# Kernel optimization log

Measured on AMD Instinct MI355X. Metric: run time of the kernel, lower is better.

## Reference

```python
"""Two-layer interleaved hybrid decoder trunk (causal).

Layer i uses token mixer (i mod 2):
  layer 0: multi-scale causal pooling mixer (PoolFormer style, windows 2/4/8/16 over four channel groups)
  layer 1: differential attention (Diff-Transformer style) with ALiBi distance penalties
Each layer is wrapped by a macaron pair of half-step SwiGLU FFNs (Conformer style).
Every sub-layer uses DeepNorm post-normalisation: x <- LayerNorm(alpha * x + sublayer(x)).

Input  x: (BATCH, SEQ, D_MODEL) float32
Output  : (BATCH, SEQ, D_MODEL)
"""
import math
import jax, jax.numpy as jnp
from jax import lax

D_MODEL = 1024
BATCH = 8
SEQ = 8192
DEPTH = 2

N_MIXERS = 2
D_FF = 2816
FFN_RES = 0.5
POOL_WINDOWS = (2, 4, 8, 16)
POOL_GROUPS = len(POOL_WINDOWS)
POOL_GW = D_MODEL // POOL_GROUPS
N_HEADS = 8
HEAD_DIM = D_MODEL // (2 * N_HEADS)
V_DIM = 2 * HEAD_DIM
QK_W = N_HEADS * HEAD_DIM
QKV_W = 4 * QK_W + N_HEADS * V_DIM
ATTN_SCALE = HEAD_DIM ** -0.5
Q_BLOCK = 128
LN_EPS = 1e-5
RMS_EPS = 1e-5
DEEPNORM_ALPHA = (2.0 * DEPTH) ** 0.25
DEEPNORM_BETA = (8.0 * DEPTH) ** -0.25


def layer_norm(x, g, b):
    xf = x.astype(jnp.float32)
    mu = jnp.mean(xf, axis=-1, keepdims=True)
    var = jnp.mean(jnp.square(xf - mu), axis=-1, keepdims=True)
    y = (xf - mu) * lax.rsqrt(var + LN_EPS) * g.astype(jnp.float32) + b.astype(jnp.float32)
    return y.astype(x.dtype)


def deepnorm(x, y, g, b):
    return layer_norm(DEEPNORM_ALPHA * x + y, g, b)


def swiglu(x, w_in, w_out):
    gate, up = jnp.split(x @ w_in, 2, axis=-1)
    return (jax.nn.silu(gate) * up) @ w_out


def pool_mixer(x, w_pool, scale):
    """Causal multi-scale pooling: per group g, trailing mean over window w_g minus the token,
    then a per-group linear map and a per-channel scale. Cumulative-sum form."""
    B, S, D = x.shape
    xf = x.astype(jnp.float32)
    c = jnp.cumsum(xf, axis=1)
    pos = jnp.arange(S)
    outs = []
    for g, w in enumerate(POOL_WINDOWS):
        sl = slice(g * POOL_GW, (g + 1) * POOL_GW)
        cg = c[..., sl]
        shifted = jnp.pad(cg[:, :S - w], ((0, 0), (w, 0), (0, 0)))
        count = jnp.minimum(pos + 1, w).astype(jnp.float32)[None, :, None]
        d = ((cg - shifted) / count - xf[..., sl]).astype(x.dtype)
        outs.append(d @ w_pool[g])
    return jnp.concatenate(outs, axis=-1) * scale


def diff_attention(x, w_qkv, lam_q1, lam_k1, lam_q2, lam_k2, subln_g, w_o, lambda_init):
    """Causal differential attention with ALiBi on both softmax maps, swept in 128-query blocks."""
    B, S, _ = x.shape
    qkv = x @ w_qkv
    q1, q2, k1, k2, v = jnp.split(qkv, [QK_W, 2 * QK_W, 3 * QK_W, 4 * QK_W], axis=-1)

    def heads(t, d):
        return t.reshape(B, S, N_HEADS, d).transpose(0, 2, 1, 3)

    q1, q2, k1, k2 = (heads(t, HEAD_DIM) for t in (q1, q2, k1, k2))
    vf = heads(v, V_DIM).astype(jnp.float32)

    lam = (jnp.exp(jnp.sum(lam_q1.astype(jnp.float32) * lam_k1.astype(jnp.float32)))
           - jnp.exp(jnp.sum(lam_q2.astype(jnp.float32) * lam_k2.astype(jnp.float32)))
           + lambda_init)

    slopes = jnp.exp2(-8.0 * jnp.arange(1, N_HEADS + 1, dtype=jnp.float32) / N_HEADS)
    n_blocks = S // Q_BLOCK
    k_pos = jnp.arange(S)

    def to_blocks(t):
        return t.reshape(B, N_HEADS, n_blocks, Q_BLOCK, HEAD_DIM).transpose(2, 0, 1, 3, 4)

    def one_block(args):
        q1b, q2b, blk = args
        q_pos = blk * Q_BLOCK + jnp.arange(Q_BLOCK)
        dist = (q_pos[:, None] - k_pos[None, :]).astype(jnp.float32)
        causal = dist >= 0
        bias = -slopes[:, None, None] * dist

        def probs(qb, k):
            s = jnp.einsum('bhqd,bhkd->bhqk', qb, k).astype(jnp.float32) * ATTN_SCALE + bias
            return jax.nn.softmax(jnp.where(causal, s, -jnp.inf), axis=-1)

        a = probs(q1b, k1) - lam * probs(q2b, k2)
        return jnp.einsum('bhqk,bhke->bhqe', a, vf)

    o = lax.map(one_block, (to_blocks(q1), to_blocks(q2), jnp.arange(n_blocks)))
    o = o.transpose(1, 0, 3, 2, 4).reshape(B, S, N_HEADS, V_DIM)
    o = o * lax.rsqrt(jnp.mean(jnp.square(o), axis=-1, keepdims=True) + RMS_EPS)
    o = o * subln_g.astype(jnp.float32) * (1.0 - lambda_init)
    return o.reshape(B, S, N_HEADS * V_DIM).astype(x.dtype) @ w_o


def setup_inputs(seed: int = 0) -> dict:
    key = jax.random.key(seed)
    ks = iter(jax.random.split(key, 64))
    f32 = jnp.float32

    def nrm(shape, scale):
        return jax.random.normal(next(ks), shape, f32) * scale

    def gain(n):
        return 1.0 + 0.02 * jax.random.normal(next(ks), (n,), f32)

    def bias(n):
        return 0.02 * jax.random.normal(next(ks), (n,), f32)

    def ffn():
        return (nrm((D_MODEL, 2 * D_FF), D_MODEL ** -0.5),
                nrm((D_FF, D_MODEL), D_FF ** -0.5 * DEEPNORM_BETA))

    inp = {"x": jax.random.normal(next(ks), (BATCH, SEQ, D_MODEL), f32)}
    inp["l0_ffn1_w_in"], inp["l0_ffn1_w_out"] = ffn()
    inp["l0_ln1_g"], inp["l0_ln1_b"] = gain(D_MODEL), bias(D_MODEL)
    inp["l0_pool_w"] = nrm((POOL_GROUPS, POOL_GW, POOL_GW), POOL_GW ** -0.5 * DEEPNORM_BETA)
    inp["l0_pool_scale"] = gain(D_MODEL)
    inp["l0_ln2_g"], inp["l0_ln2_b"] = gain(D_MODEL), bias(D_MODEL)
    inp["l0_ffn2_w_in"], inp["l0_ffn2_w_out"] = ffn()
    inp["l0_ln3_g"], inp["l0_ln3_b"] = gain(D_MODEL), bias(D_MODEL)
    inp["l1_ffn1_w_in"], inp["l1_ffn1_w_out"] = ffn()
    inp["l1_ln1_g"], inp["l1_ln1_b"] = gain(D_MODEL), bias(D_MODEL)
    inp["l1_w_qkv"] = nrm((D_MODEL, QKV_W), D_MODEL ** -0.5)
    inp["l1_lam_q1"] = nrm((HEAD_DIM,), 0.1)
    inp["l1_lam_k1"] = nrm((HEAD_DIM,), 0.1)
    inp["l1_lam_q2"] = nrm((HEAD_DIM,), 0.1)
    inp["l1_lam_k2"] = nrm((HEAD_DIM,), 0.1)
    inp["l1_subln_g"] = gain(V_DIM)
    inp["l1_w_o"] = nrm((N_HEADS * V_DIM, D_MODEL), (N_HEADS * V_DIM) ** -0.5 * DEEPNORM_BETA)
    inp["l1_ln2_g"], inp["l1_ln2_b"] = gain(D_MODEL), bias(D_MODEL)
    inp["l1_ffn2_w_in"], inp["l1_ffn2_w_out"] = ffn()
    inp["l1_ln3_g"], inp["l1_ln3_b"] = gain(D_MODEL), bias(D_MODEL)
    return inp


def reference(x,
              l0_ffn1_w_in, l0_ffn1_w_out, l0_ln1_g, l0_ln1_b,
              l0_pool_w, l0_pool_scale, l0_ln2_g, l0_ln2_b,
              l0_ffn2_w_in, l0_ffn2_w_out, l0_ln3_g, l0_ln3_b,
              l1_ffn1_w_in, l1_ffn1_w_out, l1_ln1_g, l1_ln1_b,
              l1_w_qkv, l1_lam_q1, l1_lam_k1, l1_lam_q2, l1_lam_k2, l1_subln_g, l1_w_o,
              l1_ln2_g, l1_ln2_b,
              l1_ffn2_w_in, l1_ffn2_w_out, l1_ln3_g, l1_ln3_b):
    layers = [
        dict(ffn1=(l0_ffn1_w_in, l0_ffn1_w_out), ln1=(l0_ln1_g, l0_ln1_b),
             mix=(l0_pool_w, l0_pool_scale), ln2=(l0_ln2_g, l0_ln2_b),
             ffn2=(l0_ffn2_w_in, l0_ffn2_w_out), ln3=(l0_ln3_g, l0_ln3_b)),
        dict(ffn1=(l1_ffn1_w_in, l1_ffn1_w_out), ln1=(l1_ln1_g, l1_ln1_b),
             mix=(l1_w_qkv, l1_lam_q1, l1_lam_k1, l1_lam_q2, l1_lam_k2, l1_subln_g, l1_w_o),
             ln2=(l1_ln2_g, l1_ln2_b),
             ffn2=(l1_ffn2_w_in, l1_ffn2_w_out), ln3=(l1_ln3_g, l1_ln3_b)),
    ]
    for i in range(DEPTH):
        p = layers[i]
        x = deepnorm(x, FFN_RES * swiglu(x, *p["ffn1"]), *p["ln1"])
        if i % N_MIXERS == 0:
            y = pool_mixer(x, *p["mix"])
        else:
            lambda_init = 0.8 - 0.6 * math.exp(-0.3 * i)
            y = diff_attention(x, *p["mix"], lambda_init)
        x = deepnorm(x, y, *p["ln2"])
        x = deepnorm(x, FFN_RES * swiglu(x, *p["ffn2"]), *p["ln3"])
    return x
```

## Files before the change

### kernel.hip

```cpp
#include <hip/hip_runtime.h>
#include <hip/hip_cooperative_groups.h>
#include <cstdio>
#include <cstdint>
namespace cg = cooperative_groups;
namespace pg8 {
#define PG8_LAS __attribute__((address_space(3)))
typedef unsigned short bf16_t;
typedef short bf16x8 __attribute__((ext_vector_type(8)));
typedef float f32x4 __attribute__((ext_vector_type(4)));
typedef unsigned u32x4 __attribute__((ext_vector_type(4)));
constexpr int BM = 256, BK = 64, HALF = 128, HTB = HALF * BK * 2  , STAGE_BYTES = 8 * HTB, NXCD = 8, WGM = 8;

__host__ __device__ __forceinline__ int lds_byte(int r, int c) { const int st = (r >> 4) * 2 + (c >> 5), rr = r & 15, cc = c & 31, ob = rr * 64 + cc * 2; return st * 1024 + (ob ^ (((ob >> 9) & 1) << 5)); }
__host__ __device__ __forceinline__ void stage_rc(int b, int& R, int& C) { const int st = b / 1024, sb = b % 1024, swz = sb ^ (((sb >> 9) & 1) << 5); R = (st >> 1) * 16 + swz / 64; C = (st & 1) * 32 + (swz % 64) / 2; }
__host__ __device__ __forceinline__ int perm32(int rho) { const int n = rho >> 4, i = rho & 15; return 8 * (i >> 2) + 4 * n + (i & 3); }

struct Unit { int pm, pn; };
struct Gemm { const bf16_t* A; const bf16_t* Bt; int M, N, K, lda, ldb, apn; };

struct StaticOrder {
    int nM, nN, nwg, G, c, rev;
    __host__ __device__ void init(int M, int N, int G_, int c_, int rev_ = 0) { nM = M / BM; nN = N / BM; nwg = nM * nN; G = G_; c = c_; rev = rev_; }
    __host__ __device__ bool next(int i, Unit& u) const {
        const long L = (long)i * G + c; if (L >= nwg) return false;
// ... 293 lines not shown
  const bf16*Qw=Q+(rowbase+q0+wid*QBLK)*PQ;
  const bf16*Kh=K+(rowbase+(long)T0*KVBLK)*PQ,*Vh=V+(rowbase+(long)T0*KVBLK)*PQ;
  const unsigned lds0=(unsigned)(uintptr_t)shm;
  float*wsf=(float*)(shm+LDS_WS)+wid*64;
  const unsigned koff=(unsigned)(lane*PQ+wid*8)*2u, voff=(unsigned)((16*(wid&3)+(lane>>2))*PQ+(wid>>2)*32+(lane&3)*8)*2u;
  const unsigned kdst=lds0+LDS_K+wid*1024, vdst=lds0+LDS_V+wid*1024;
  #define DMA_K(t,slot) glds16s<0>(Kh+(long)(t)*KVBLK*PQ,koff,(unsigned)__builtin_amdgcn_readfirstlane(kdst+(slot)))
  #define DMA_V(t,slot) do{ glds16s<0>(Vh+(long)(t)*KVBLK*PQ,voff,(unsigned)__builtin_amdgcn_readfirstlane(vdst+2*(slot))); glds16s<0>(Vh+(long)(t)*KVBLK*PQ+64,voff,(unsigned)__builtin_amdgcn_readfirstlane(vdst+2*(slot)+8192)); }while(0)
  const int vb0=(int)(lds0+LDS_V)+((lane>>4)&1)*32+(lane&3)*8+(4*hi+((lane&15)>>2))*64;
  const char*Kbase=shm+LDS_K; bf16x8 kf[8];
  const lds_cptr shm3=(lds_cptr)shm; const lds_cptr kp0=shm3+LDS_K+hi*1024+r32*16; const lds_cptr vp0=shm3+LDS_V+((lane>>4)&1)*32+(lane&3)*8+(4*hi+((lane&15)>>2))*64;
  const int NT=(q0+QB)/KVBLK-T0;
  DMA_K(0,0);DMA_V(0,0);DMA_K(1,SLOTB);
  bf16x8 qr[4];
  #pragma unroll
  for(int d0=0;d0<4;++d0)qr[d0]=*reinterpret_cast<const bf16x8*>(&Qw[(long)r32*PQ+d0*16+hi*8]);
  typedef __attribute__((address_space(3))) bf16x8* lds_q8; const lds_q8 qpark=(lds_q8)((__attribute__((address_space(3))) char*)shm+LDS_OST+wid*8192+lane*16);
  #pragma unroll
  for(int d0=0;d0<4;++d0)qpark[d0*64]=qr[d0];
  #define QLD(d0) (qpark[(d0)*64])
  float mhat=0.f,l_reg=0.f;f32x16 o[4];o[0]=f32x16{};o[1]=f32x16{};o[2]=f32x16{};o[3]=f32x16{};const int qrel=wid*QBLK+r32;
  f32x16 negm;
  #pragma unroll
  for(int r=0;r<16;++r)negm[r]=sl*(float)(T0*KVBLK+crow(r,hi)-(q0+qrel));
  asm volatile("":"+v"(negm));
  #define CMASK(P0,P1,t) do{int jb_=(t)-(NT-4); if(jb_>=0)cmask(P0,P1,jb_,qrel,hi);}while(0)
  bool resc=false;
  #define START(P0,P1) do{ const float rm=rowmax(P0,P1); resc=false; \
    { const float dl=rm; mhat=fadd_s(mhat,dl); \
      _Pragma("unroll") for(int r=0;r<16;++r){P0[r]=fsub_s(P0[r],dl);P1[r]=fsub_s(P1[r],dl);} \
      { const float adj_=sl64-dl; _Pragma("unroll") for(int r=0;r<16;++r)negm[r]+=adj_; } asm volatile("":"+v"(negm)); } \
    _Pragma("unroll") for(int r=0;r<16;++r)P0[r]=__builtin_amdgcn_exp2f(P0[r]); }while(0)
  #define RESC() do{ if(resc){ asm volatile("s_waitcnt lgkmcnt(0)":::"memory"); \
      _Pragma("unroll") for(int d_=0;d_<4;++d_) _Pragma("unroll") for(int r=0;r<16;++r)o[d_][r]*=wsf[crow(r,hi)]; } }while(0)
  f32x16 pA0,pA1,pB0,pB1;
  int sl_prev=0,sl_cur=0,sl_next=SLOTB;
  #define ROT() do{sl_prev=sl_cur;sl_cur=sl_next;sl_next=(sl_next==(NSLOT-1)*SLOTB)?0:sl_next+SLOTB;}while(0)
  DMA_K(2,2*SLOTB);
  WAIT_BAR(3);
  qkt(pA0,pA1,Kbase,qr,negm,r32,hi);asm volatile("s_nop 15\n\ts_nop 7":"+v"(pA0),"+v"(pA1));
  _Pragma("unroll") for(int r=0;r<16;++r)pA1[r]+=sl32;
  CMASK(pA0,pA1,0);
  START(pA0,pA1);
  _Pragma("unroll") for(int r=0;r<16;++r)pA1[r]=__builtin_amdgcn_exp2f(pA1[r]);
  WAIT_BAR(0);
  DMA_K(3,0);DMA_V(1,SLOTB);
  ROT();
  kload8(kf,kp0+sl_cur);
  WAIT_BAR(3);
  s16x4 vlo[8],vhi[8]; u32x4 pw0,pw1,pw2,pw3;
  #define PKW(P,B) cvtpk_s(P[B],P[B+1])
  #define PAF(k) __builtin_bit_cast(bf16x8,pw##k)
  #define VFR(i) (bf16x8){vlo[i][0],vlo[i][1],vlo[i][2],vlo[i][3],vhi[i][0],vhi[i][1],vhi[i][2],vhi[i][3]}
  #define PIN(x) asm volatile("":"+v"(x))
  #define MX3(a,b,c) __builtin_fmaxf(__builtin_fmaxf((a),(b)),(c))
  #define GAPA(MF,A0,A1,A2,A3,W0,W1,PW) do{ MF; sacc+=A0; sacc+=A1; sacc+=A2; sacc+=A3; PIN(sacc); W0; W1; PIN(PW); SBAR(); }while(0)
  #define EX(v) __builtin_amdgcn_exp2f(v)
  #define GAPB2(MF,X,B) do{ MF; X[B]=EX(X[B]); X[B+1]=EX(X[B+1]); PIN(X); SBAR(); }while(0)
  #define VRD(i) do{ vlo[i]=vtr(vp_+(((i)>>2)*4096+((i)&3)*1024)); vhi[i]=vtr(vp_+(((i)>>2)*4096+((i)&3)*1024+512)); }while(0)
  #define VRD2(i) do{ vlo[i]=vtr(vp_+((2+((i)>>2))*4096+((i)&3)*1024)); vhi[i]=vtr(vp_+((2+((i)>>2))*4096+((i)&3)*1024+512)); }while(0)
  #define KRD(G,j) do{ if(G){ kload2(kf,kp0+sl_next,j); SBAR(); } }while(0)
  #define STEP(C0,C1,P0,P1,t,GK,GV,GL) do{ SBAR(); \
    const lds_cptr vp_=vp0+2*sl_prev; \
    const bf16x8 q0_=QLD(0),q1_=QLD(1); \
    VRD(0); SBAR(); float sacc=(P0[0]+P0[1]); \
    GAPA(C0=__builtin_amdgcn_mfma_f32_32x32x16_bf16(kf[0],q0_,negm,0,0,0), P0[2],P0[3],P0[4],P0[5],     pw0[0]=PKW(P0,0), pw0[1]=PKW(P0,2), pw0); \
    VRD(4); SBAR(); GAPA(C1=__builtin_amdgcn_mfma_f32_32x32x16_bf16(kf[1],q0_,negm,0,0,0), P0[6],P0[7],P0[8],P0[9],     pw0[2]=PKW(P0,4), pw0[3]=PKW(P0,6), pw0); \
    const bf16x8 q2_=QLD(2); VRD(1); SBAR(); GAPA(C0=__builtin_amdgcn_mfma_f32_32x32x16_bf16(kf[2],q1_,C0,0,0,0),   P0[10],P0[11],P0[12],P0[13], pw1[0]=PKW(P0,8), pw1[1]=PKW(P0,10), pw1); \
    VRD(5); SBAR(); GAPA(C1=__builtin_amdgcn_mfma_f32_32x32x16_bf16(kf[3],q1_,C1,0,0,0),   P0[14],P0[15],P1[0],P1[1],   pw1[2]=PKW(P0,12),pw1[3]=PKW(P0,14), pw1); \
    const bf16x8 q3_=QLD(3); VRD(2); SBAR(); GAPA(C0=__builtin_amdgcn_mfma_f32_32x32x16_bf16(kf[4],q2_,C0,0,0,0),   P1[2],P1[3],P1[4],P1[5],     pw2[0]=PKW(P1,0), pw2[1]=PKW(P1,2), pw2); \
    VRD(6); SBAR(); GAPA(C1=__builtin_amdgcn_mfma_f32_32x32x16_bf16(kf[5],q2_,C1,0,0,0),   P1[6],P1[7],P1[8],P1[9],     pw2[2]=PKW(P1,4), pw2[3]=PKW(P1,6), pw2); \
    VRD(3); SBAR(); GAPA(C0=__builtin_amdgcn_mfma_f32_32x32x16_bf16(kf[6],q3_,C0,0,0,0),   P1[10],P1[11],P1[12],P1[13], pw3[0]=PKW(P1,8), pw3[1]=PKW(P1,10), pw3); \
    VRD(7); SBAR(); GAPA(C1=__builtin_amdgcn_mfma_f32_32x32x16_bf16(kf[7],q3_,C1,0,0,0),   P1[14],P1[15],0.f,0.f,       pw3[2]=PKW(P1,12),pw3[3]=PKW(P1,14), pw3); \
    l_reg+=sacc; \
    if(GK){DMA_K((t)+3,sl_cur);} if(GV){DMA_V((t)+1,sl_next);} \
    _Pragma("unroll") for(int r=0;r<16;++r)C1[r]+=sl32; \
    CMASK(C0,C1,t); \
    { float a=MX3(C0[0],C0[1],C1[0]),b=MX3(C0[2],C0[3],C1[1]); a=MX3(a,C1[2],C1[3]); \
      _Pragma("unroll") for(int r=4;r<16;r+=4){a=MX3(a,C0[r],C0[r+1]);b=MX3(b,C0[r+2],C0[r+3]);a=MX3(a,C1[r],C1[r+1]);b=MX3(b,C1[r+2],C1[r+3]);} \
      float rm=__builtin_fmaxf(a,b); { auto rr=__builtin_amdgcn_permlane32_swap(__float_as_uint(rm),__float_as_uint(rm),false,false); rm=__builtin_fmaxf(__uint_as_float(rr[0]),__uint_as_float(rr[1])); } \
      resc=false; float adj_=sl64; \
      if(__builtin_expect(__any(rm>(float)THRL),0)){ const float dl=__builtin_fmaxf(rm,0.f); mhat+=dl; adj_-=dl; \
        _Pragma("unroll") for(int r=0;r<16;++r){C0[r]-=dl;C1[r]-=dl;} \
        const float f=__builtin_amdgcn_exp2f(-dl); l_reg*=f; if(hi==0)wsf[r32]=f; resc=true; } \
      _Pragma("unroll") for(int r=0;r<16;++r)negm[r]+=adj_; asm volatile("":"+v"(negm)); } \
    SBAR(); \
    GAPB2(o[0]=__builtin_amdgcn_mfma_f32_32x32x16_bf16(PAF(0),VFR(0),o[0],0,0,0), C0,0); VRD2(0); SBAR(); \
    GAPB2(o[1]=__builtin_amdgcn_mfma_f32_32x32x16_bf16(PAF(0),VFR(4),o[1],0,0,0), C0,2); VRD2(4); SBAR(); \
    KRD(GL,0); GAPB2(o[0]=__builtin_amdgcn_mfma_f32_32x32x16_bf16(PAF(1),VFR(1),o[0],0,0,0), C0,4); VRD2(1); SBAR(); \
    KRD(GL,1); GAPB2(o[1]=__builtin_amdgcn_mfma_f32_32x32x16_bf16(PAF(1),VFR(5),o[1],0,0,0), C0,6); VRD2(5); SBAR(); \
    KRD(GL,2); GAPB2(o[0]=__builtin_amdgcn_mfma_f32_32x32x16_bf16(PAF(2),VFR(2),o[0],0,0,0), C0,8); VRD2(2); SBAR(); \
    KRD(GL,3); GAPB2(o[1]=__builtin_amdgcn_mfma_f32_32x32x16_bf16(PAF(2),VFR(6),o[1],0,0,0), C0,10); VRD2(6); SBAR(); \
    GAPB2(o[0]=__builtin_amdgcn_mfma_f32_32x32x16_bf16(PAF(3),VFR(3),o[0],0,0,0), C0,12); VRD2(3); SBAR(); \
    GAPB2(o[1]=__builtin_amdgcn_mfma_f32_32x32x16_bf16(PAF(3),VFR(7),o[1],0,0,0), C0,14); VRD2(7); SBAR(); \
    GAPB2(o[2]=__builtin_amdgcn_mfma_f32_32x32x16_bf16(PAF(0),VFR(0),o[2],0,0,0), C1,0); \
    GAPB2(o[3]=__builtin_amdgcn_mfma_f32_32x32x16_bf16(PAF(0),VFR(4),o[3],0,0,0), C1,2); \
    GAPB2(o[2]=__builtin_amdgcn_mfma_f32_32x32x16_bf16(PAF(1),VFR(1),o[2],0,0,0), C1,4); \
    GAPB2(o[3]=__builtin_amdgcn_mfma_f32_32x32x16_bf16(PAF(1),VFR(5),o[3],0,0,0), C1,6); \
    GAPB2(o[2]=__builtin_amdgcn_mfma_f32_32x32x16_bf16(PAF(2),VFR(2),o[2],0,0,0), C1,8); \
    GAPB2(o[3]=__builtin_amdgcn_mfma_f32_32x32x16_bf16(PAF(2),VFR(6),o[3],0,0,0), C1,10); \
    GAPB2(o[2]=__builtin_amdgcn_mfma_f32_32x32x16_bf16(PAF(3),VFR(3),o[2],0,0,0), C1,12); \
    GAPB2(o[3]=__builtin_amdgcn_mfma_f32_32x32x16_bf16(PAF(3),VFR(7),o[3],0,0,0), C1,14); \
    }while(0)
  int t=1;
  #undef CMASK
  #define CMASK(P0,P1,t) do{}while(0)
  for(;t+5<NT;t+=2){
    STEP(pB0,pB1,pA0,pA1,t,true,true,true);     WAIT_BAR(3); RESC(); ROT();
    STEP(pA0,pA1,pB0,pB1,t+1,true,true,true);   WAIT_BAR(3); RESC(); ROT();
  }
  #undef CMASK
  #define CMASK(P0,P1,t) do{int jb_=(t)-(NT-4); if(jb_>=0)cmask(P0,P1,jb_,qrel,hi);}while(0)
  #define ENDW(tt) do{ if((tt)+3<NT){WAIT_BAR(3);} else if((tt)+2<NT){WAIT_BAR(2);} else {WAIT_BAR(0);} }while(0)
  for(;t+1<NT;t+=2){
    STEP(pB0,pB1,pA0,pA1,t,(t+3<NT),(t+1<NT),(t+1<NT));       ENDW(t);   RESC(); ROT();
    STEP(pA0,pA1,pB0,pB1,t+1,(t+4<NT),(t+2<NT),(t+2<NT));     ENDW(t+1); RESC(); ROT();
  }
  STEP(pB0,pB1,pA0,pA1,NT-1,false,false,false); RESC();
  { float sacc=pB0[0]+pB0[1]; _Pragma("unroll") for(int r=2;r<16;++r)sacc+=pB0[r]; _Pragma("unroll") for(int r=0;r<16;++r)sacc+=pB1[r]; l_reg+=sacc;
    pw0=(u32x4){PKW(pB0,0),PKW(pB0,2),PKW(pB0,4),PKW(pB0,6)};pw1=(u32x4){PKW(pB0,8),PKW(pB0,10),PKW(pB0,12),PKW(pB0,14)};pw2=(u32x4){PKW(pB1,0),PKW(pB1,2),PKW(pB1,4),PKW(pB1,6)};pw3=(u32x4){PKW(pB1,8),PKW(pB1,10),PKW(pB1,12),PKW(pB1,14)};
    SBAR(); pv(o,vb0+2*sl_cur,PAF(0),PAF(1),PAF(2),PAF(3)); }
  #undef PKW
  #undef PAF
  #undef VFR
  #undef PIN
  #undef MX3
  #undef GAPA
  #undef GAPB2
  #undef VRD2
  #undef EX
  #undef VRD
  #undef KRD
  #undef STEP
  #undef ENDW
  {auto rr=__builtin_amdgcn_permlane32_swap(__float_as_uint(l_reg),__float_as_uint(l_reg),false,false);l_reg=__uint_as_float(rr[0])+__uint_as_float(rr[1]);}
  if(hi==0)wsf[32+r32]=l_reg;asm volatile("s_waitcnt lgkmcnt(0)":::"memory");
  float rli[16];
  #pragma unroll
  for(int r=0;r<16;++r)rli[r]=__builtin_amdgcn_rcpf(wsf[32+crow(r,hi)]);
  bf16*Ow=O+(rowbase+q0+wid*QBLK)*PO;
  { bf16*stg=(bf16*)(shm+LDS_OST)+wid*4096;
    #pragma unroll
    for(int r=0;r<16;++r){const int orow=crow(r,hi);
      #pragma unroll
      for(int d0=0;d0<4;++d0)stg[orow*128+d0*32+r32]=__float2bfloat16(o[d0][r]*rli[r]);}
    asm volatile("s_waitcnt lgkmcnt(0)":::"memory");
    #pragma unroll
    for(int i=0;i<8;++i){const int row=i*4+(lane>>4),ch=lane&15; const u32x4 v=*(const u32x4*)(stg+row*128+ch*8); ATTN_STORE16(Ow+(long)row*PO+ch*8,v);} }
  asm volatile("s_waitcnt lgkmcnt(0)\n\ts_barrier":::"memory");
  #undef QLD
  #undef DMA_K
  #undef DMA_V
  #undef CMASK
  #undef START
  #undef RESC
  #undef ROT
}
constexpr int ATTN_LDS_BYTES=LDS_BYTES;
template<int THRL=8> __device__ __forceinline__ void attn_phase(char*lds,const bf16*QKV,bf16*OP,unsigned*ctl){
  volatile __attribute__((address_space(3))) unsigned* qword=(volatile __attribute__((address_space(3))) unsigned*)(__attribute__((address_space(3))) char*)lds+(140*1024/4);
  const int x0=(int)(__builtin_amdgcn_s_getreg((3<<11)|20)&7u);
  for(int qi=0;qi<8;++qi){ const int b=(x0+qi)&7;
  for(;;){
    if(threadIdx.x==0){ const unsigned i=__hip_atomic_fetch_add(ctl+256+16*b,1u,__ATOMIC_RELAXED,__HIP_MEMORY_SCOPE_AGENT); *qword=i; }
    asm volatile("s_waitcnt lgkmcnt(0)\n\ts_barrier":::"memory");
    const int idx=__builtin_amdgcn_readfirstlane((int)*qword);
    asm volatile("s_waitcnt lgkmcnt(0)\n\ts_barrier":::"memory");
    if(idx>=16*NQB)break;
    const int grp=idx>>5,h=7-(grp>>1),mp=grp&1,qb=NQB-1-(idx&31);
    const float sl=__builtin_ldexpf(1.4426950408889634f,-(h+1));
    const float qn2=__uint_as_float(__hip_atomic_load(ctl+b*32+mp*8+h,__ATOMIC_RELAXED,__HIP_MEMORY_SCOPE_AGENT)),kn2=__uint_as_float(__hip_atomic_load(ctl+b*32+16+mp*8+h,__ATOMIC_RELAXED,__HIP_MEMORY_SCOPE_AGENT));
    const float thr=2.04f*sqrtf(qn2*kn2)+152.f, xs=(float)(qb*QB-63)-thr/sl;
    int T0=0; if(xs>=0.f){ T0=((int)(xs*(1.f/64.f))+1)&~1; if(T0>4*qb)T0=4*qb; }
    T0=__builtin_amdgcn_readfirstlane(T0);
    attn_unit<THRL>((long)b*SEQ,qb,QKV+mp*512+h*64,QKV+1024+mp*512+h*64,QKV+2048+h*128,OP+mp*1024+h*128,sl,T0,lds);
  } }
}
#undef SBAR
#undef WAIT_BAR
}
constexpr int NWAVES = 8;
constexpr int BATCH = 8, SEQL = 8192, DMODEL = 1024, DFF = 2816, NQKV = 3072;
constexpr int MROWS = BATCH * SEQL;
constexpr float LN_EPS = 1e-5f, RMS_EPS = 1e-5f;
constexpr float DN_ALPHA = 1.41421356237309515f;
constexpr float LAMBDA_INIT = 0.35550906759096927f;
constexpr size_t MiB = 1u << 20;
constexpr size_t WS_WIN = 2 * MiB, WIN_BYTES = 11 * MiB;
constexpr size_t WS_WOUT = 46 * MiB, WOUT_BYTES = 11 * MiB / 2;
constexpr size_t WS_WQKV = 68 * MiB, WS_WO = 74 * MiB, WS_PW = 76 * MiB;
constexpr size_t WS_Z = 80 * MiB;
constexpr size_t WS_XB = 336 * MiB;
constexpr size_t WS_H = 464 * MiB;
constexpr size_t WS_XL = 848 * MiB;
constexpr size_t WS_END = 912 * MiB;
constexpr int LDS_BYTES = 147456;
#define GAS __attribute__((address_space(1)))
#define LAS __attribute__((address_space(3)))
typedef unsigned short bf16;
typedef unsigned v4u __attribute__((ext_vector_type(4)));
typedef unsigned v2u __attribute__((ext_vector_type(2)));
typedef float f32x4 __attribute__((ext_vector_type(4)));
#define LDS_WAIT() asm volatile("s_waitcnt lgkmcnt(0)" ::: "memory")
__device__ __forceinline__ unsigned pk2(float lo, float hi) { return pg8::cvt_pk_bf16(lo, hi); }
__device__ __forceinline__ float wave_sum(float v) {
#pragma unroll
    for (int o = 1; o < 64; o <<= 1) v += __shfl_xor(v, o);
    return v;
}
__device__ __forceinline__ void p0_transpose_item(const float* W, int K, int N, bf16* WT, int mode, int row_off, LAS float* scr, int item, int lane) {
    const int nblk = N / 32, kb = item / nblk, nb = item % nblk, k0 = 64 * kb, n0 = 32 * nb;
    int r0 = row_off + n0;
    if (mode == 1) { const int j = n0 < DFF ? n0 : n0 - DFF; r0 = (j >> 7) * 256 + (j & 127) + (n0 < DFF ? 0 : 128); }
#pragma unroll 8
    for (int i = 0; i < 32; ++i) { const int kk = 2 * i + (lane >> 5); scr[kk * 33 + (lane & 31)] = W[(size_t)(k0 + kk) * N + n0 + (lane & 31)]; }
    LDS_WAIT(); asm volatile("" ::: "memory");
    const int c = lane & 7;
#pragma unroll
    for (int j = 0; j < 4; ++j) { const int n = (lane >> 3) + 8 * j; const LAS float* s = scr + (8 * c) * 33 + n;
        v4u o; o.x = pk2(s[0 * 33], s[1 * 33]); o.y = pk2(s[2 * 33], s[3 * 33]); o.z = pk2(s[4 * 33], s[5 * 33]); o.w = pk2(s[6 * 33], s[7 * 33]);
        *(GAS v4u*)(WT + (size_t)(r0 + n) * K + k0 + 8 * c) = o; }
    LDS_WAIT(); asm volatile("" ::: "memory");
}
struct Args { const float* in[30]; float* out; unsigned char* ws; };

__device__ __forceinline__ void prologue(const Args& a, LAS unsigned char* lds, int gw, int NGW, int wave, int lane) {
    LAS float* scr = (LAS float*)(lds + wave * 16384);
    unsigned char* ws = a.ws;
    constexpr int I_IN = (DMODEL / 64) * (2 * DFF / 32), I_OUT = (DFF / 64) * (DMODEL / 32), I_QKV = (DMODEL / 64) * (NQKV / 32), I_O = (DMODEL / 64) * (DMODEL / 32), I_P = (256 / 64) * (256 / 32);
    constexpr int NITEMS = 4 * I_IN + 4 * I_OUT + I_QKV + I_O + 4 * I_P;
    for (int it = gw; it < NITEMS; it += NGW) {
        int r = it;
        if (r < 4 * I_IN) { const int f = r / I_IN; const int idx = f == 0 ? 1 : f == 1 ? 9 : f == 2 ? 13 : 26;
            p0_transpose_item(a.in[idx], DMODEL, 2 * DFF, (bf16*)(ws + WS_WIN + f * WIN_BYTES), 1, 0, scr, r % I_IN, lane); continue; } r -= 4 * I_IN;
        if (r < 4 * I_OUT) { const int f = r / I_OUT; const int idx = f == 0 ? 2 : f == 1 ? 10 : f == 2 ? 14 : 27;
            p0_transpose_item(a.in[idx], DFF, DMODEL, (bf16*)(ws + WS_WOUT + f * WOUT_BYTES), 0, 0, scr, r % I_OUT, lane); continue; } r -= 4 * I_OUT;
        if (r < I_QKV) { p0_transpose_item(a.in[17], DMODEL, NQKV, (bf16*)(ws + WS_WQKV), 0, 0, scr, r, lane); continue; } r -= I_QKV;
        if (r < I_O) { p0_transpose_item(a.in[23], DMODEL, DMODEL, (bf16*)(ws + WS_WO), 0, 0, scr, r, lane); continue; } r -= I_O;
        { const int g = r / I_P; p0_transpose_item(a.in[5] + (size_t)g * 65536, 256, 256, (bf16*)(ws + WS_PW), 0, g * 256, scr, r % I_P, lane); }
    }
    const GAS f32x4* x4 = (const GAS f32x4*)a.in[0]; GAS v4u* xb = (GAS v4u*)(ws + WS_XB);
    const size_t n8 = (size_t)MROWS * DMODEL / 8, nthr = (size_t)NGW * 64;
#pragma unroll 4
    for (size_t i = (size_t)gw * 64 + lane; i < n8; i += nthr) { const f32x4 p = x4[2 * i], q = x4[2 * i + 1];
        v4u o; o.x = pk2(p.x, p.y); o.y = pk2(p.z, p.w); o.z = pk2(q.x, q.y); o.w = pk2(q.z, q.w); xb[i] = o; }
}
template <int R, bool IN_F32, bool OUT_F32> __device__ __forceinline__ void ln_pass(const float* xin, const bf16* Y, const float* g, const float* b, float* xout, bf16* XB, unsigned char* XL, int gw, int NGW, int lane) {
    f32x4 gv[4], bv[4];
#pragma unroll
    for (int j = 0; j < 4; ++j) { const int c4 = (j >> 1) * 128 + lane * 2 + (j & 1); gv[j] = ((const GAS f32x4*)g)[c4]; bv[j] = ((const GAS f32x4*)b)[c4]; }
    for (int m0 = gw * R; m0 < MROWS; m0 += NGW * R) {
        f32x4 v[R][4]; v4u yy[R][2]; float s[R], s2[R];
        if (IN_F32) {
#pragma unroll
            for (int r = 0; r < R; ++r) { const GAS f32x4* xr = (const GAS f32x4*)(xin + (size_t)(m0 + r) * DMODEL) + lane * 2; const GAS v4u* yr = (const GAS v4u*)(Y + (size_t)(m0 + r) * DMODEL) + lane;
                v[r][0] = xr[0]; v[r][1] = xr[1]; v[r][2] = xr[128]; v[r][3] = xr[129]; yy[r][0] = yr[0]; yy[r][1] = yr[64]; }
        } else {
            v4u hh[R][2]; v2u ll[R][2];
#pragma unroll
            for (int r = 0; r < R; ++r) { const GAS v4u* hr = (const GAS v4u*)(XB + (size_t)(m0 + r) * DMODEL) + lane; const GAS v2u* lr = (const GAS v2u*)(XL + (size_t)(m0 + r) * DMODEL) + lane; const GAS v4u* yr = (const GAS v4u*)(Y + (size_t)(m0 + r) * DMODEL) + lane;
                hh[r][0] = hr[0]; hh[r][1] = hr[64]; ll[r][0] = lr[0]; ll[r][1] = lr[64]; yy[r][0] = yr[0]; yy[r][1] = yr[64]; }
#pragma unroll
            for (int r = 0; r < R; ++r)
#pragma unroll
                for (int h = 0; h < 2; ++h) { const unsigned hw[4] = {hh[r][h].x, hh[r][h].y, hh[r][h].z, hh[r][h].w}; const int lw[2] = {(int)ll[r][h].x, (int)ll[r][h].y};
#pragma unroll
                    for (int q = 0; q < 2; ++q) { const float c = 1.0f / 512.0f;
                        v[r][2 * h + q] = (f32x4){__uint_as_float(hw[2 * q] << 16) + __builtin_amdgcn_cvt_f32_fp8(lw[q], 0) * c, __uint_as_float(hw[2 * q] & 0xffff0000u) + __builtin_amdgcn_cvt_f32_fp8(lw[q], 1) * c,
                                                  __uint_as_float(hw[2 * q + 1] << 16) + __builtin_amdgcn_cvt_f32_fp8(lw[q], 2) * c, __uint_as_float(hw[2 * q + 1] & 0xffff0000u) + __builtin_amdgcn_cvt_f32_fp8(lw[q], 3) * c}; } }
        }
#pragma unroll
        for (int r = 0; r < R; ++r) { const unsigned yw[8] = {yy[r][0].x, yy[r][0].y, yy[r][0].z, yy[r][0].w, yy[r][1].x, yy[r][1].y, yy[r][1].z, yy[r][1].w}; s[r] = 0.f;
#pragma unroll
            for (int j = 0; j < 4; ++j) { const f32x4 yv = (f32x4){__uint_as_float(yw[2 * j] << 16), __uint_as_float(yw[2 * j] & 0xffff0000u), __uint_as_float(yw[2 * j + 1] << 16), __uint_as_float(yw[2 * j + 1] & 0xffff0000u)};
                v[r][j] = v[r][j] * DN_ALPHA + yv; s[r] += (v[r][j].x + v[r][j].y) + (v[r][j].z + v[r][j].w); } }
#pragma unroll
        for (int o = 1; o < 64; o <<= 1)
#pragma unroll
            for (int r = 0; r < R; ++r) s[r] += __shfl_xor(s[r], o);
#pragma unroll
        for (int r = 0; r < R; ++r) { const float mean = s[r] * (1.f / DMODEL); s2[r] = 0.f;
#pragma unroll
            for (int j = 0; j < 4; ++j) { v[r][j] = v[r][j] - mean; s2[r] += (v[r][j].x * v[r][j].x + v[r][j].y * v[r][j].y) + (v[r][j].z * v[r][j].z + v[r][j].w * v[r][j].w); } }
#pragma unroll
        for (int o = 1; o < 64; o <<= 1)
#pragma unroll
            for (int r = 0; r < R; ++r) s2[r] += __shfl_xor(s2[r], o);
#pragma unroll
        for (int r = 0; r < R; ++r) { const float rstd = 1.f / sqrtf(s2[r] * (1.f / DMODEL) + LN_EPS);
#pragma unroll
            for (int j = 0; j < 4; ++j) v[r][j] = v[r][j] * rstd * gv[j] + bv[j];
            if (OUT_F32) { GAS f32x4* xo = (GAS f32x4*)(xout + (size_t)(m0 + r) * DMODEL) + lane * 2; xo[0] = v[r][0]; xo[1] = v[r][1]; xo[128] = v[r][2]; xo[129] = v[r][3]; }
            else { GAS v4u* o8 = (GAS v4u*)(XB + (size_t)(m0 + r) * DMODEL) + lane; GAS v2u* l8 = (GAS v2u*)(XL + (size_t)(m0 + r) * DMODEL) + lane;
#pragma unroll
                for (int h = 0; h < 2; ++h) { unsigned hw[4]; int lw[2];
#pragma unroll
                    for (int q = 0; q < 2; ++q) { const f32x4 x = v[r][2 * h + q]; hw[2 * q] = pk2(x.x, x.y); hw[2 * q + 1] = pk2(x.z, x.w);
                        const float l0 = (x.x - __uint_as_float(hw[2 * q] << 16)) * 512.f, l1 = (x.y - __uint_as_float(hw[2 * q] & 0xffff0000u)) * 512.f, l2 = (x.z - __uint_as_float(hw[2 * q + 1] << 16)) * 512.f, l3 = (x.w - __uint_as_float(hw[2 * q + 1] & 0xffff0000u)) * 512.f;
                        int p = __builtin_amdgcn_cvt_pk_fp8_f32(l0, l1, 0, false); lw[q] = __builtin_amdgcn_cvt_pk_fp8_f32(l2, l3, p, true); }
                    o8[64 * h] = (v4u){hw[0], hw[1], hw[2], hw[3]}; l8[64 * h] = (v2u){(unsigned)lw[0], (unsigned)lw[1]}; } }
        }
    }
}
__device__ __forceinline__ void pool_diff_pass(const bf16* XB, const unsigned char* XL, bf16* DB, int gw, int NGW, int lane) {
#define XLOAD(roff) ({ const v2u h_ = hc[(long)(roff) * 256]; const int l_ = (int)lc[(long)(roff) * 256]; const float c_ = 1.0f / 512.0f; \
        (f32x4){__uint_as_float(h_.x << 16) + __builtin_amdgcn_cvt_f32_fp8(l_, 0) * c_, __uint_as_float(h_.x & 0xffff0000u) + __builtin_amdgcn_cvt_f32_fp8(l_, 1) * c_, \
                __uint_as_float(h_.y << 16) + __builtin_amdgcn_cvt_f32_fp8(l_, 2) * c_, __uint_as_float(h_.y & 0xffff0000u) + __builtin_amdgcn_cvt_f32_fp8(l_, 3) * c_}; })
    for (int it = gw; it < (MROWS / 32) * 4; it += NGW) {
        const int g = it & 3, r0 = (it >> 2) * 32, t0 = r0 & (SEQL - 1), w = 2 << g;
        const GAS v2u* hc = (const GAS v2u*)(XB + (size_t)r0 * DMODEL + g * 256) + lane;
        const GAS unsigned* lc = (const GAS unsigned*)(XL + (size_t)r0 * DMODEL + g * 256) + lane;
        GAS v2u* dc = (GAS v2u*)(DB + (size_t)r0 * DMODEL + g * 256) + lane;
        f32x4 s = (f32x4){0.f, 0.f, 0.f, 0.f};
        if (t0 > 0) for (int i = 1; i <= w; ++i) s += XLOAD(-i);
        const float rw = 1.0f / (float)w;
        for (int j0 = 0; j0 < 32; j0 += 8) { f32x4 xv[8], xo[8];
#pragma unroll
            for (int k = 0; k < 8; ++k) { const int j = j0 + k, t = t0 + j; xv[k] = XLOAD(j); xo[k] = XLOAD(t >= w ? j - w : j); }
#pragma unroll
            for (int k = 0; k < 8; ++k) { const int j = j0 + k, t = t0 + j; s += xv[k]; if (t >= w) s -= xo[k];
                const float rc = t + 1 < w ? 1.0f / (float)(t + 1) : rw;
                const f32x4 d = s * rc - xv[k]; v2u o; o.x = pk2(d.x, d.y); o.y = pk2(d.z, d.w); dc[(long)j * 256] = o; } }
    }
#undef XLOAD
}
__device__ __forceinline__ void attn_combine_pass(const bf16* OP, const float* lq1, const float* lk1, const float* lq2, const float* lk2, const float* sg, bf16* OB, int gw, int NGW, int lane) {
    const float lam = __expf(wave_sum(lq1[lane] * lk1[lane])) - __expf(wave_sum(lq2[lane] * lk2[lane])) + LAMBDA_INIT;
    float gl[16];
#pragma unroll
    for (int i = 0; i < 16; ++i) gl[i] = sg[(lane & 7) * 16 + i] * (1.0f - LAMBDA_INIT);
    for (int m0 = gw * 4; m0 < MROWS; m0 += NGW * 4) {
        v4u A0[4], A1[4], B0[4], B1[4];
#pragma unroll
        for (int r = 0; r < 4; ++r) { const GAS v4u* p1 = (const GAS v4u*)(OP + (size_t)(m0 + r) * 2048) + lane * 2; const GAS v4u* p2 = p1 + 128; A0[r] = p1[0]; A1[r] = p1[1]; B0[r] = p2[0]; B1[r] = p2[1]; }
#pragma unroll
        for (int r = 0; r < 4; ++r) { const int m = m0 + r; const v4u a0 = A0[r], a1 = A1[r], b0 = B0[r], b1 = B1[r];
        unsigned aw[8] = {a0.x, a0.y, a0.z, a0.w, a1.x, a1.y, a1.z, a1.w}, bw[8] = {b0.x, b0.y, b0.z, b0.w, b1.x, b1.y, b1.z, b1.w};
        float o[16]; float ss = 0.f;
#pragma unroll
        for (int i = 0; i < 8; ++i) { const float x0 = __uint_as_float(aw[i] << 16), x1 = __uint_as_float(aw[i] & 0xffff0000u), y0 = __uint_as_float(bw[i] << 16), y1 = __uint_as_float(bw[i] & 0xffff0000u);
            o[2 * i] = x0 - lam * y0; o[2 * i + 1] = x1 - lam * y1; ss += o[2 * i] * o[2 * i] + o[2 * i + 1] * o[2 * i + 1]; }
        ss += __shfl_xor(ss, 1); ss += __shfl_xor(ss, 2); ss += __shfl_xor(ss, 4);
        const float rs = 1.0f / sqrtf(ss * (1.0f / 128.0f) + RMS_EPS);
        v4u w0, w1;
        w0.x = pk2(o[0] * rs * gl[0], o[1] * rs * gl[1]); w0.y = pk2(o[2] * rs * gl[2], o[3] * rs * gl[3]); w0.z = pk2(o[4] * rs * gl[4], o[5] * rs * gl[5]); w0.w = pk2(o[6] * rs * gl[6], o[7] * rs * gl[7]);
        w1.x = pk2(o[8] * rs * gl[8], o[9] * rs * gl[9]); w1.y = pk2(o[10] * rs * gl[10], o[11] * rs * gl[11]); w1.z = pk2(o[12] * rs * gl[12], o[13] * rs * gl[13]); w1.w = pk2(o[14] * rs * gl[14], o[15] * rs * gl[15]);
        GAS v4u* q = (GAS v4u*)(OB + (size_t)m * DMODEL) + lane * 2; q[0] = w0; q[1] = w1; }
    }
}

#define XB_TMO      128
#define XB_XCNT(j)  (256  + 64 * (j))
#define XB_XSUB(j)  (1280 + 64 * (j))
#define XB_XGEN(j)  (2304 + 64 * (j))
#define XB_TOP      3328
#define XB_TOPGEN   3392
#define XCD_BAR_WORDS 3456
#define XB_SPIN_CAP (1u << 18)

__device__ __forceinline__ unsigned xb_ld(unsigned* p)              { return __hip_atomic_load(p, __ATOMIC_RELAXED, __HIP_MEMORY_SCOPE_AGENT); }
__device__ __forceinline__ unsigned xb_add(unsigned* p, unsigned v) { return __hip_atomic_fetch_add(p, v, __ATOMIC_RELAXED, __HIP_MEMORY_SCOPE_AGENT); }
__device__ __forceinline__ unsigned xb_xcc_id() { return (unsigned)__builtin_amdgcn_s_getreg((3 << 11) | 20) & 0xFu; }
#define XB_SPIN(cond, bar) do { unsigned _sp = 0; while (cond) { __builtin_amdgcn_s_sleep(1); \
    if ((++_sp & 255u) == 0u) { if (xb_ld(&(bar)[XB_TMO])) break; if (_sp > XB_SPIN_CAP) { atomicAdd(&(bar)[XB_TMO], 1u); break; } } } } while (0)

struct XcdBarrier {
    unsigned* bar; unsigned x;
    volatile LAS unsigned* st;
};

__device__ __forceinline__ XcdBarrier xcd_barrier_post(unsigned* bar, volatile LAS unsigned* st) {
    XcdBarrier b; b.bar = bar; b.x = xb_xcc_id(); b.st = st;
    if (threadIdx.x == 0) (void)xb_add(&bar[XB_XCNT(b.x)], 1u);
    return b;
}
__device__ __forceinline__ void xcd_barrier_complete(unsigned* bar, unsigned x, unsigned& nloc, unsigned& nx) {
    const unsigned G = gridDim.x * gridDim.y * gridDim.z;
    unsigned sum, cnt, mine, sp = 0u;
    for (;;) {
        sum = 0u; cnt = 0u; mine = 0u;
#pragma unroll
        for (unsigned j = 0; j < 16; ++j) { const unsigned c = xb_ld(&bar[XB_XCNT(j)]); sum += c; cnt += (c > 0u) ? 1u : 0u; mine = (j == x) ? c : mine; }
        if (sum == G) break;
        __builtin_amdgcn_s_sleep(1);
        if ((++sp & 255u) == 0u) { if (xb_ld(&bar[XB_TMO])) break; if (sp > XB_SPIN_CAP) { atomicAdd(&bar[XB_TMO], 1u); break; } }
    }
    nloc = mine > 0u ? mine : 1u; nx = cnt > 0u ? cnt : 1u;
}

__device__ __forceinline__ void xcd_barrier(const XcdBarrier& b) {
    asm volatile("s_waitcnt vmcnt(0)" ::: "memory");
    __syncthreads();
    if (threadIdx.x == 0) {
        unsigned* bar = b.bar;
        __builtin_amdgcn_s_waitcnt(0);
        unsigned nloc = b.st[0], nx = b.st[1];
        if (nloc == 0u) { xcd_barrier_complete(bar, b.x, nloc, nx); b.st[0] = nloc; b.st[1] = nx; }
        const unsigned old = xb_add(&bar[XB_XSUB(b.x)], 1u);
        const unsigned gen = old / nloc;
        if (old + 1u == (gen + 1u) * nloc) {
            __builtin_amdgcn_fence(__ATOMIC_RELEASE, "agent");
            asm volatile("s_waitcnt vmcnt(0)" ::: "memory");
            const unsigned og = xb_add(&bar[XB_TOP], 1u);
            const unsigned tg = og / nx;
            if (og + 1u == (tg + 1u) * nx) xb_add(&bar[XB_TOPGEN], 1u);
            else XB_SPIN(xb_ld(&bar[XB_TOPGEN]) == tg, bar);
            __builtin_amdgcn_fence(__ATOMIC_ACQUIRE, "agent");
            xb_add(&bar[XB_XGEN(b.x)], 1u);
            asm volatile("s_waitcnt vmcnt(0)" ::: "memory");
        } else {
            XB_SPIN(xb_ld(&bar[XB_XGEN(b.x)]) == gen, bar);
            __builtin_amdgcn_fence(__ATOMIC_ACQUIRE, "agent");
            asm volatile("s_waitcnt vmcnt(0)" ::: "memory");
        }
    }
    __syncthreads();
}

__device__ __forceinline__ void norm_pass(const bf16* QKV, unsigned* tab, int gw, int NGW, int lane) {
    for (int c = gw; c < MROWS / 32; c += NGW) {
        const int r0 = c * 32, b = r0 / SEQL; float mx[4] = {0.f, 0.f, 0.f, 0.f};
#pragma unroll 4
        for (int i = 0; i < 32; ++i) { const GAS v4u* p = (const GAS v4u*)(QKV + (size_t)(r0 + i) * NQKV) + lane;
#pragma unroll
            for (int j = 0; j < 4; ++j) { const v4u w = p[64 * j]; float ss = 0.f; const unsigned ww[4] = {w.x, w.y, w.z, w.w};
#pragma unroll
                for (int k = 0; k < 4; ++k) { const float lo = __uint_as_float(ww[k] << 16), hi = __uint_as_float(ww[k] & 0xffff0000u); ss += lo * lo + hi * hi; }
                ss += __shfl_xor(ss, 1); ss += __shfl_xor(ss, 2); ss += __shfl_xor(ss, 4); mx[j] = fmaxf(mx[j], ss); } }
        if ((lane & 7) == 0) {
#pragma unroll
            for (int j = 0; j < 4; ++j) atomicMax(tab + b * 32 + j * 8 + (lane >> 3), __float_as_uint(mx[j])); }
    }
}

__global__ void __launch_bounds__(NWAVES * 64, 2) mk_fwd(Args args) {
    extern __shared__ __attribute__((aligned(16))) unsigned char lds[];
    cg::grid_group grid = cg::this_grid();
    LAS unsigned char* L = (LAS unsigned char*)lds;
    const int wave = __builtin_amdgcn_readfirstlane((int)threadIdx.x >> 6);
#define lane ({ int t_ = threadIdx.x; asm volatile("" : "+v"(t_)); t_ & 63; })
    const int G = gridDim.x, bx = blockIdx.x, vcu = (G % 8 == 0) ? (bx % 8) * (G / 8) + bx / 8 : bx;
    const int gw = vcu * NWAVES + wave, NGW = G * NWAVES;
    unsigned char* ws = args.ws;
    unsigned char* XL = ws + WS_XL; bf16* Y = (bf16*)(ws + WS_Z); bf16* XB = (bf16*)(ws + WS_XB); bf16* H = (bf16*)(ws + WS_H);
#define GEMM_SWIGLU(f) do { pg8::Gemm g_{XB, (const bf16*)(ws + WS_WIN + (f) * WIN_BYTES), MROWS, 2 * DFF, DMODEL, DMODEL, DMODEL, 0}; pg8::StaticOrder S_; S_.init(MROWS, 2 * DFF, G, bx); \
        pg8::EpiSwiglu E_{H, DFF}; pg8::gemm_phase<pg8::EpiSwiglu, pg8::StaticOrder, PG8_ALIGN, PG8_SP2>(L, g_, S_, E_); } while (0)
#define GEMM_DOWN(f) do { pg8::Gemm g_{H, (const bf16*)(ws + WS_WOUT + (f) * WOUT_BYTES), MROWS, DMODEL, DFF, DFF, DFF, 0}; pg8::StaticOrder S_; S_.init(MROWS, DMODEL, G, bx, 1); \
        pg8::EpiScaleBf16 E_{Y, nullptr, 0.5f}; pg8::gemm_phase<pg8::EpiScaleBf16, pg8::StaticOrder, PG8_ALIGN, PG8_SP2>(L, g_, S_, E_); } while (0)
#define FFN(f, ig, ib, INF, OUTF) do { GEMM_SWIGLU(f); SYNC(); GEMM_DOWN(f); SYNC(); ln_pass<4, INF, OUTF>(args.in[0], Y, args.in[ig], args.in[ib], args.out, XB, XL, gw, NGW, lane); SYNC(); } while (0)

    unsigned* ctl = (unsigned*)ws;
    volatile LAS unsigned* bst = (volatile LAS unsigned*)(L + 141 * 1024);
    if (threadIdx.x < 2) bst[threadIdx.x] = 0u;
    if (bx == 0) for (int i = threadIdx.x; i < 8192; i += NWAVES * 64) ctl[i] = 0u;
    prologue(args, L, gw, NGW, wave, lane);
    __syncthreads(); grid.sync();
    const XcdBarrier xbar = xcd_barrier_post(ctl + 4096, bst);
#define SYNC() xcd_barrier(xbar)
    FFN(0, 3, 4, true, false);
    pool_diff_pass(XB, XL, H, gw, NGW, lane); SYNC();
    { pg8::Gemm g_{H, (const bf16*)(ws + WS_PW), MROWS, DMODEL, 256, DMODEL, 256, 512}; pg8::StaticOrder S_; S_.init(MROWS, DMODEL, G, bx);
      pg8::EpiScaleBf16 E_{Y, args.in[6], 0.f}; pg8::gemm_phase<pg8::EpiScaleBf16, pg8::StaticOrder, PG8_ALIGN, PG8_SP2>(L, g_, S_, E_); }
    SYNC(); ln_pass<4, false, false>(nullptr, Y, args.in[7], args.in[8], nullptr, XB, XL, gw, NGW, lane); SYNC();
    FFN(1, 11, 12, false, false);
    FFN(2, 15, 16, false, false);
    { pg8::Gemm g_{XB, (const bf16*)(ws + WS_WQKV), MROWS, NQKV, DMODEL, DMODEL, DMODEL, 0}; pg8::StaticOrder S_; S_.init(MROWS, NQKV, G, bx);
      pg8::EpiBf16<0> E_{H, NQKV, nullptr, 1024, 1024, attn_body::C2}; pg8::gemm_phase<pg8::EpiBf16<0>, pg8::StaticOrder, PG8_ALIGN, PG8_SP2>(L, g_, S_, E_); }
    SYNC();
    norm_pass(H, ctl, gw, NGW, lane); SYNC();
    attn_body::attn_phase<16>((char*)lds, (const attn_body::bf16*)H, (attn_body::bf16*)Y, ctl);
    SYNC();
    attn_combine_pass((const bf16*)Y, args.in[18], args.in[19], args.in[20], args.in[21], args.in[22], H, gw, NGW, lane);
    SYNC();
    { pg8::Gemm g_{H, (const bf16*)(ws + WS_WO), MROWS, DMODEL, DMODEL, DMODEL, DMODEL, 0}; pg8::StaticOrder S_; S_.init(MROWS, DMODEL, G, bx);
      pg8::EpiScaleBf16 E_{Y, nullptr, 1.0f}; pg8::gemm_phase<pg8::EpiScaleBf16, pg8::StaticOrder, PG8_ALIGN, PG8_SP2>(L, g_, S_, E_); }
    SYNC(); ln_pass<4, false, false>(nullptr, Y, args.in[24], args.in[25], nullptr, XB, XL, gw, NGW, lane); SYNC();
    FFN(3, 28, 29, false, true);
#undef lane
}

extern "C" void kernel_launch(void* const* d_in, const int* in_sizes, int n_in, void* d_out, int out_size, void* d_ws, size_t ws_size, hipStream_t stream) {
    static int grid = 0;
    if (grid == 0) {
        if (n_in != 30 || in_sizes[0] != MROWS * DMODEL || out_size != MROWS * DMODEL || ws_size < WS_END) { fprintf(stderr, "kernel_launch: unexpected shapes: n_in %d in0 %d out %d ws %zu\n", n_in, n_in > 0 ? in_sizes[0] : -1, out_size, ws_size); grid = -1; return; }
        int dev = 0, cus = 0, per_cu = 0;
        hipGetDevice(&dev); hipDeviceGetAttribute(&cus, hipDeviceAttributeMultiprocessorCount, dev);
        if (hipFuncSetAttribute((const void*)mk_fwd, hipFuncAttributeMaxDynamicSharedMemorySize, LDS_BYTES) != hipSuccess) { fprintf(stderr, "kernel_launch: hipFuncSetAttribute failed\n"); grid = -1; return; }
        if (hipOccupancyMaxActiveBlocksPerMultiprocessor(&per_cu, (const void*)mk_fwd, NWAVES * 64, LDS_BYTES) != hipSuccess || per_cu < 1) { fprintf(stderr, "kernel_launch: occupancy query says %d blocks per CU\n", per_cu); per_cu = 1; }
        (void)hipGetLastError();
        grid = cus * per_cu;
    }
    if (grid < 0) return;
    Args a{};
    for (int i = 0; i < 30; ++i) a.in[i] = (const float*)d_in[i];
    a.out = (float*)d_out; a.ws = (unsigned char*)d_ws;
    void* kargs[] = {&a};
    hipError_t e = hipLaunchCooperativeKernel((const void*)mk_fwd, dim3(grid), dim3(NWAVES * 64), kargs, LDS_BYTES, stream);
    if (e != hipSuccess) fprintf(stderr, "cooperative launch failed: %s (grid %d)\n", hipGetErrorString(e), grid);
}
```

Measured before the change: 6.907 ms.

## Apply pool GEMM before pooling and fuse pooling into DeepNorm LayerNorm pass

Pooling is linear, so the order is swapped: the per-group linear map now runs first on the hi part (bf16) of the normalised activations, and the causal windowed mean minus token is applied to the GEMM output inside the LayerNorm pass. This removes the separate pool_diff pass, the intermediate pooled buffer and one grid barrier. The trade-off is precision: the GEMM input no longer includes the fp8 low-part correction, and the running sums now work on bf16 GEMM outputs.

```diff
diff --git a/kernel.hip b/kernel.hip
--- a/kernel.hip
+++ b/kernel.hip
@@ -619,6 +619,70 @@
         }
     }
 }
+__device__ __forceinline__ void ln_pool_pass(const bf16* Zp, const float* pscale, const float* g, const float* b, bf16* XB, unsigned char* XL, int gw, int NGW, int lane) {
+    f32x4 gv[4], bv[4], pv[4];
+#pragma unroll
+    for (int j = 0; j < 4; ++j) { const int c4 = (j >> 1) * 128 + lane * 2 + (j & 1); gv[j] = ((const GAS f32x4*)g)[c4]; bv[j] = ((const GAS f32x4*)b)[c4]; pv[j] = ((const GAS f32x4*)pscale)[c4]; }
+    const int wA = lane < 32 ? 2 : 4, wB = lane < 32 ? 8 : 16;
+#define BF4LO(q) ((f32x4){__uint_as_float((q).x << 16), __uint_as_float((q).x & 0xffff0000u), __uint_as_float((q).y << 16), __uint_as_float((q).y & 0xffff0000u)})
+#define BF4HI(q) ((f32x4){__uint_as_float((q).z << 16), __uint_as_float((q).z & 0xffff0000u), __uint_as_float((q).w << 16), __uint_as_float((q).w & 0xffff0000u)})
+    for (int c = gw; c < MROWS / 32; c += NGW) {
+        const int r0 = c * 32, t0 = r0 & (SEQL - 1);
+        const GAS v4u* zp = (const GAS v4u*)(Zp + (size_t)r0 * DMODEL) + lane;
+        f32x4 s[4] = {(f32x4){0.f, 0.f, 0.f, 0.f}, (f32x4){0.f, 0.f, 0.f, 0.f}, (f32x4){0.f, 0.f, 0.f, 0.f}, (f32x4){0.f, 0.f, 0.f, 0.f}};
+        if (t0 > 0) for (int i = 1; i <= 16; ++i) { const v4u qa = zp[-(long)(i <= wA ? i : 1) * 128], qb = zp[-(long)(i <= wB ? i : 1) * 128 + 64]; const float ma = i <= wA ? 1.f : 0.f, mb = i <= wB ? 1.f : 0.f;
+            s[0] += BF4LO(qa) * ma; s[1] += BF4HI(qa) * ma; s[2] += BF4LO(qb) * mb; s[3] += BF4HI(qb) * mb; }
+        for (int j0 = 0; j0 < 32; j0 += 2) {
+            v4u hh[2][2], zc[2][2], zo[2][2]; v2u ll[2][2]; f32x4 v[2][4]; float sm[2], s2[2];
+#pragma unroll
+            for (int r = 0; r < 2; ++r) { const int j = j0 + r, t = t0 + j; const size_t m = (size_t)(r0 + j);
+                const GAS v4u* hr = (const GAS v4u*)(XB + m * DMODEL) + lane; const GAS v2u* lr = (const GAS v2u*)(XL + m * DMODEL) + lane;
+                hh[r][0] = hr[0]; hh[r][1] = hr[64]; ll[r][0] = lr[0]; ll[r][1] = lr[64];
+                zc[r][0] = zp[(long)j * 128]; zc[r][1] = zp[(long)j * 128 + 64];
+                zo[r][0] = zp[(long)(t >= wA ? j - wA : j) * 128]; zo[r][1] = zp[(long)(t >= wB ? j - wB : j) * 128 + 64]; }
+#pragma unroll
+            for (int r = 0; r < 2; ++r) { const int t = t0 + j0 + r; const float ma = t >= wA ? 1.f : 0.f, mb = t >= wB ? 1.f : 0.f;
+                const float rca = 1.0f / (float)(t + 1 < wA ? t + 1 : wA), rcb = 1.0f / (float)(t + 1 < wB ? t + 1 : wB);
+                const f32x4 z0 = BF4LO(zc[r][0]), z1 = BF4HI(zc[r][0]), z2 = BF4LO(zc[r][1]), z3 = BF4HI(zc[r][1]);
+                s[0] += z0 - BF4LO(zo[r][0]) * ma; s[1] += z1 - BF4HI(zo[r][0]) * ma; s[2] += z2 - BF4LO(zo[r][1]) * mb; s[3] += z3 - BF4HI(zo[r][1]) * mb;
+                const f32x4 y[4] = {(s[0] * rca - z0) * pv[0], (s[1] * rca - z1) * pv[1], (s[2] * rcb - z2) * pv[2], (s[3] * rcb - z3) * pv[3]};
+                sm[r] = 0.f;
+#pragma unroll
+                for (int h = 0; h < 2; ++h) { const unsigned hw[4] = {hh[r][h].x, hh[r][h].y, hh[r][h].z, hh[r][h].w}; const int lw[2] = {(int)ll[r][h].x, (int)ll[r][h].y};
+#pragma unroll
+                    for (int q = 0; q < 2; ++q) { const float cc = 1.0f / 512.0f;
+                        const f32x4 x = (f32x4){__uint_as_float(hw[2 * q] << 16) + __builtin_amdgcn_cvt_f32_fp8(lw[q], 0) * cc, __uint_as_float(hw[2 * q] & 0xffff0000u) + __builtin_amdgcn_cvt_f32_fp8(lw[q], 1) * cc,
+                                                 __uint_as_float(hw[2 * q + 1] << 16) + __builtin_amdgcn_cvt_f32_fp8(lw[q], 2) * cc, __uint_as_float(hw[2 * q + 1] & 0xffff0000u) + __builtin_amdgcn_cvt_f32_fp8(lw[q], 3) * cc};
+                        v[r][2 * h + q] = x * DN_ALPHA + y[2 * h + q]; sm[r] += (v[r][2 * h + q].x + v[r][2 * h + q].y) + (v[r][2 * h + q].z + v[r][2 * h + q].w); } } }
+#pragma unroll
+            for (int o = 1; o < 64; o <<= 1)
+#pragma unroll
+                for (int r = 0; r < 2; ++r) sm[r] += __shfl_xor(sm[r], o);
+#pragma unroll
+            for (int r = 0; r < 2; ++r) { const float mean = sm[r] * (1.f / DMODEL); s2[r] = 0.f;
+#pragma unroll
+                for (int j = 0; j < 4; ++j) { v[r][j] = v[r][j] - mean; s2[r] += (v[r][j].x * v[r][j].x + v[r][j].y * v[r][j].y) + (v[r][j].z * v[r][j].z + v[r][j].w * v[r][j].w); } }
+#pragma unroll
+            for (int o = 1; o < 64; o <<= 1)
+#pragma unroll
+                for (int r = 0; r < 2; ++r) s2[r] += __shfl_xor(s2[r], o);
+#pragma unroll
+            for (int r = 0; r < 2; ++r) { const float rstd = 1.f / sqrtf(s2[r] * (1.f / DMODEL) + LN_EPS); const size_t m = (size_t)(r0 + j0 + r);
+#pragma unroll
+                for (int j = 0; j < 4; ++j) v[r][j] = v[r][j] * rstd * gv[j] + bv[j];
+                GAS v4u* o8 = (GAS v4u*)(XB + m * DMODEL) + lane; GAS v2u* l8 = (GAS v2u*)(XL + m * DMODEL) + lane;
+#pragma unroll
+                for (int h = 0; h < 2; ++h) { unsigned hw[4]; int lw[2];
+#pragma unroll
+                    for (int q = 0; q < 2; ++q) { const f32x4 x = v[r][2 * h + q]; hw[2 * q] = pk2(x.x, x.y); hw[2 * q + 1] = pk2(x.z, x.w);
+                        const float l0 = (x.x - __uint_as_float(hw[2 * q] << 16)) * 512.f, l1 = (x.y - __uint_as_float(hw[2 * q] & 0xffff0000u)) * 512.f, l2 = (x.z - __uint_as_float(hw[2 * q + 1] << 16)) * 512.f, l3 = (x.w - __uint_as_float(hw[2 * q + 1] & 0xffff0000u)) * 512.f;
+                        int p = __builtin_amdgcn_cvt_pk_fp8_f32(l0, l1, 0, false); lw[q] = __builtin_amdgcn_cvt_pk_fp8_f32(l2, l3, p, true); }
+                    o8[64 * h] = (v4u){hw[0], hw[1], hw[2], hw[3]}; l8[64 * h] = (v2u){(unsigned)lw[0], (unsigned)lw[1]}; } }
+        }
+    }
+#undef BF4LO
+#undef BF4HI
+}
 __device__ __forceinline__ void pool_diff_pass(const bf16* XB, const unsigned char* XL, bf16* DB, int gw, int NGW, int lane) {
 #define XLOAD(roff) ({ const v2u h_ = hc[(long)(roff) * 256]; const int l_ = (int)lc[(long)(roff) * 256]; const float c_ = 1.0f / 512.0f; \
         (f32x4){__uint_as_float(h_.x << 16) + __builtin_amdgcn_cvt_f32_fp8(l_, 0) * c_, __uint_as_float(h_.x & 0xffff0000u) + __builtin_amdgcn_cvt_f32_fp8(l_, 1) * c_, \
@@ -775,10 +839,9 @@
     const XcdBarrier xbar = xcd_barrier_post(ctl + 4096, bst);
 #define SYNC() xcd_barrier(xbar)
     FFN(0, 3, 4, true, false);
-    pool_diff_pass(XB, XL, H, gw, NGW, lane); SYNC();
-    { pg8::Gemm g_{H, (const bf16*)(ws + WS_PW), MROWS, DMODEL, 256, DMODEL, 256, 512}; pg8::StaticOrder S_; S_.init(MROWS, DMODEL, G, bx);
-      pg8::EpiScaleBf16 E_{Y, args.in[6], 0.f}; pg8::gemm_phase<pg8::EpiScaleBf16, pg8::StaticOrder, PG8_ALIGN, PG8_SP2>(L, g_, S_, E_); }
-    SYNC(); ln_pass<4, false, false>(nullptr, Y, args.in[7], args.in[8], nullptr, XB, XL, gw, NGW, lane); SYNC();
+    { pg8::Gemm g_{XB, (const bf16*)(ws + WS_PW), MROWS, DMODEL, 256, DMODEL, 256, 512}; pg8::StaticOrder S_; S_.init(MROWS, DMODEL, G, bx);
+      pg8::EpiScaleBf16 E_{Y, nullptr, 1.0f}; pg8::gemm_phase<pg8::EpiScaleBf16, pg8::StaticOrder, PG8_ALIGN, PG8_SP2>(L, g_, S_, E_); }
+    SYNC(); ln_pool_pass(Y, args.in[6], args.in[7], args.in[8], XB, XL, gw, NGW, lane); SYNC();
     FFN(1, 11, 12, false, false);
     FFN(2, 15, 16, false, false);
     { pg8::Gemm g_{XB, (const bf16*)(ws + WS_WQKV), MROWS, NQKV, DMODEL, DMODEL, DMODEL, 0}; pg8::StaticOrder S_; S_.init(MROWS, NQKV, G, bx);
```

Result: faster. 6.741 ms (-2.4%).
